# Performance work log

Measured on AMD Instinct MI355X. Metric: run time of the kernel, lower is better.

## Reference

```python
"""Hybrid chunk-causal streaming-encoder trunk (4 layers).

Even layers: one combined input projection feeding two parallel head groups:
  A) differential attention (4 heads, block-causal chunk mask, NoPE)
  B) multi-scale trailing mean-pooling mixer (4 channel groups, windows 2/4/8/16)
whose outputs are concatenated and mapped by one output projection.
Odd layers: gated linear attention (GLA, 4 heads, low-rank forget gate, chunked form).
Every layer: pre-RMSNorm token mixer + residual, pre-RMSNorm squared-ReLU MLP + residual.
Final RMSNorm.

Input  x: (BATCH, SEQ, D_MODEL) float32
Output  : (BATCH, SEQ, D_MODEL)
"""
import math
import jax
import jax.numpy as jnp
from jax import lax

D_MODEL = 1024
BATCH = 4
SEQ = 8192
DEPTH = 4

CHUNK = 64
N_EVEN = (DEPTH + 1) // 2
N_ODD = DEPTH // 2
RMS_EPS = 1e-6

DIFF_HEADS = 4
DIFF_HEAD_DIM = 64
DIFF_V_DIM = 2 * DIFF_HEAD_DIM
DIFF_WIDTH = DIFF_HEADS * DIFF_V_DIM
Q_BLOCK = 128

POOL_WINDOWS = (2, 4, 8, 16)
POOL_GROUPS = len(POOL_WINDOWS)
POOL_WIDTH = D_MODEL // 2
POOL_GROUP_DIM = POOL_WIDTH // POOL_GROUPS
AB_IN_WIDTH = 3 * DIFF_WIDTH + POOL_WIDTH
AB_OUT_IN = DIFF_WIDTH + POOL_WIDTH

GLA_HEADS = 4
GLA_KEY_DIM = D_MODEL // 2
GLA_VAL_DIM = D_MODEL
GLA_HK = GLA_KEY_DIM // GLA_HEADS
GLA_HV = GLA_VAL_DIM // GLA_HEADS
GLA_GATE_RANK = 16
GLA_GATE_TEMP = 16.0
GLA_IN_WIDTH = 2 * GLA_KEY_DIM + 2 * GLA_VAL_DIM + GLA_GATE_RANK

D_FF = 4 * D_MODEL


def _rmsnorm(x, gain):
    xf = x.astype(jnp.float32)
    y = xf * lax.rsqrt(jnp.mean(xf * xf, axis=-1, keepdims=True) + RMS_EPS)
    return (y * gain.astype(jnp.float32)).astype(x.dtype)


def _lambda_init(layer_idx):
    return 0.8 - 0.6 * math.exp(-0.3 * layer_idx)


def _diff_attention(q, k, v, lam_params, subln_gain, layer_idx):
    bsz, seq, _ = q.shape
    q = q.reshape(bsz, seq, DIFF_HEADS, 2, DIFF_HEAD_DIM)
    k = k.reshape(bsz, seq, DIFF_HEADS, 2, DIFF_HEAD_DIM)
    q1 = q[:, :, :, 0].transpose(0, 2, 1, 3)
    q2 = q[:, :, :, 1].transpose(0, 2, 1, 3)
    k1 = k[:, :, :, 0].transpose(0, 2, 1, 3)
    k2 = k[:, :, :, 1].transpose(0, 2, 1, 3)
    v = v.reshape(bsz, seq, DIFF_HEADS, DIFF_V_DIM).transpose(0, 2, 1, 3)
    lam_p = lam_params.astype(jnp.float32)
    lam_init = _lambda_init(layer_idx)
    lam = jnp.exp(jnp.sum(lam_p[0] * lam_p[1])) - jnp.exp(jnp.sum(lam_p[2] * lam_p[3])) + lam_init
    n_blk = seq // Q_BLOCK

    def to_blocks(t):
        return t.reshape(bsz, DIFF_HEADS, n_blk, Q_BLOCK, DIFF_HEAD_DIM).transpose(2, 0, 1, 3, 4)

    key_chunk = jnp.arange(seq) // CHUNK
    scale = DIFF_HEAD_DIM ** -0.5

    def one_block(args):
        q1_b, q2_b, blk = args
        query_chunk = (blk * Q_BLOCK + jnp.arange(Q_BLOCK)) // CHUNK
        mask = key_chunk[None, :] <= query_chunk[:, None]
        s1 = jnp.einsum('bhqd,bhkd->bhqk', q1_b, k1).astype(jnp.float32) * scale
        s2 = jnp.einsum('bhqd,bhkd->bhqk', q2_b, k2).astype(jnp.float32) * scale
        p1 = jax.nn.softmax(jnp.where(mask, s1, -jnp.inf), axis=-1)
        p2 = jax.nn.softmax(jnp.where(mask, s2, -jnp.inf), axis=-1)
        p = p1 - lam * p2
        return jnp.einsum('bhqk,bhkv->bhqv', p.astype(v.dtype), v)

    o = lax.map(one_block, (to_blocks(q1), to_blocks(q2), jnp.arange(n_blk)))
    o = o.transpose(1, 2, 0, 3, 4).reshape(bsz, DIFF_HEADS, seq, DIFF_V_DIM)
    o = _rmsnorm(o, subln_gain) * (1.0 - lam_init)
    return o.transpose(0, 2, 1, 3).reshape(bsz, seq, DIFF_WIDTH)


def _pool_mixer(u, pool_w, pool_scale):
    bsz, seq, _ = u.shape
    u = u.reshape(bsz, seq, POOL_GROUPS, POOL_GROUP_DIM)
    pos = jnp.arange(seq)
    outs = []
    for g, w in enumerate(POOL_WINDOWS):
        ug = u[:, :, g].astype(jnp.float32)
        cs = jnp.cumsum(ug, axis=1)
        lagged = jnp.pad(cs, ((0, 0), (w, 0), (0, 0)))[:, :seq]
        count = jnp.minimum(pos + 1, w).astype(jnp.float32)
        outs.append((cs - lagged) / count[None, :, None] - ug)
    r = jnp.stack(outs, axis=2).astype(u.dtype)
    y = jnp.einsum('bsgc,gcd->bsgd', r, pool_w) * pool_scale.reshape(POOL_GROUPS, POOL_GROUP_DIM)
    return y.reshape(bsz, seq, POOL_WIDTH)


def _gla_mixer(h, w_in, w_gk_up, b_gk, norm_gain, w_out):
    bsz, seq, _ = h.shape
    n_chunk = seq // CHUNK
    proj = h @ w_in
    q, k, v, g_out, gk_low = jnp.split(
        proj,
        [GLA_KEY_DIM, 2 * GLA_KEY_DIM, 2 * GLA_KEY_DIM + GLA_VAL_DIM, 2 * GLA_KEY_DIM + 2 * GLA_VAL_DIM],
        axis=-1)
    log_a = jax.nn.log_sigmoid((gk_low @ w_gk_up + b_gk).astype(jnp.float32)) / GLA_GATE_TEMP

    def to_chunks(t, d):
        return t.reshape(bsz, n_chunk, CHUNK, GLA_HEADS, d).transpose(1, 0, 3, 2, 4)

    qc = to_chunks(q * (GLA_HK ** -0.5), GLA_HK)
    kc = to_chunks(k, GLA_HK)
    vc = to_chunks(v, GLA_HV)
    gc = to_chunks(log_a, GLA_HK)
    causal = jnp.tril(jnp.ones((CHUNK, CHUNK), dtype=bool))

    def step(state, inp):
        qi, ki, vi, gi = inp
        qi = qi.astype(jnp.float32)
        ki = ki.astype(jnp.float32)
        vi = vi.astype(jnp.float32)
        b = jnp.cumsum(gi, axis=2)
        o_inter = jnp.einsum('bhlk,bhkv->bhlv', qi * jnp.exp(b), state)
        diff = b[:, :, :, None, :] - b[:, :, None, :, :]
        decay = jnp.exp(jnp.where(causal[:, :, None], diff, -jnp.inf))
        attn = jnp.einsum('bhijk,bhjk->bhij', qi[:, :, :, None, :] * decay, ki)
        o_intra = jnp.einsum('bhij,bhjv->bhiv', attn, vi)
        b_last = b[:, :, -1:, :]
        new_state = (jnp.exp(b_last[:, :, 0, :])[..., None] * state
                     + jnp.einsum('bhlk,bhlv->bhkv', ki * jnp.exp(b_last - b), vi))
        return new_state, o_inter + o_intra

    state0 = jnp.zeros((bsz, GLA_HEADS, GLA_HK, GLA_HV), jnp.float32)
    _, o = lax.scan(step, state0, (qc, kc, vc, gc))
    o = o.transpose(1, 0, 3, 2, 4).reshape(bsz, seq, GLA_HEADS, GLA_HV).astype(h.dtype)
    gate = jax.nn.silu(g_out).reshape(bsz, seq, GLA_HEADS, GLA_HV)
    o = _rmsnorm(o, norm_gain) * gate
    return o.reshape(bsz, seq, GLA_VAL_DIM) @ w_out


def setup_inputs(seed: int = 0) -> dict:
    key = jax.random.key(seed)
    ks = jax.random.split(key, 17)
    f32 = jnp.float32

    def nrm(k, shape, scale):
        return jax.random.normal(k, shape, f32) * scale

    return {
        'x': nrm(ks[0], (BATCH, SEQ, D_MODEL), 1.0),
        'norm_mix': 1.0 + nrm(ks[1], (DEPTH, D_MODEL), 0.02),
        'norm_ffn': 1.0 + nrm(ks[2], (DEPTH, D_MODEL), 0.02),
        'norm_final': 1.0 + nrm(ks[3], (D_MODEL,), 0.02),
        'ab_w_in': nrm(ks[4], (N_EVEN, D_MODEL, AB_IN_WIDTH), D_MODEL ** -0.5),
        'ab_lambda': nrm(ks[5], (N_EVEN, 4, DIFF_HEAD_DIM), 0.1),
        'ab_subln': 1.0 + nrm(ks[6], (N_EVEN, DIFF_V_DIM), 0.02),
        'pool_w': nrm(ks[7], (N_EVEN, POOL_GROUPS, POOL_GROUP_DIM, POOL_GROUP_DIM), POOL_GROUP_DIM ** -0.5),
        'pool_scale': 1.0 + nrm(ks[8], (N_EVEN, POOL_WIDTH), 0.1),
        'ab_w_out': nrm(ks[9], (N_EVEN, AB_OUT_IN, D_MODEL), AB_OUT_IN ** -0.5),
        'gla_w_in': nrm(ks[10], (N_ODD, D_MODEL, GLA_IN_WIDTH), D_MODEL ** -0.5),
        'gla_w_gk_up': nrm(ks[11], (N_ODD, GLA_GATE_RANK, GLA_KEY_DIM), GLA_GATE_RANK ** -0.5),
        'gla_b_gk': nrm(ks[12], (N_ODD, GLA_KEY_DIM), 0.1),
        'gla_norm': 1.0 + nrm(ks[13], (N_ODD, GLA_HEADS, GLA_HV), 0.02),
        'gla_w_out': nrm(ks[14], (N_ODD, GLA_VAL_DIM, D_MODEL), GLA_VAL_DIM ** -0.5),
        'ffn_w1': nrm(ks[15], (DEPTH, D_MODEL, D_FF), D_MODEL ** -0.5),
        'ffn_w2': nrm(ks[16], (DEPTH, D_FF, D_MODEL), D_FF ** -0.5),
    }


def reference(x, norm_mix, norm_ffn, norm_final, ab_w_in, ab_lambda, ab_subln, pool_w, pool_scale,
              ab_w_out, gla_w_in, gla_w_gk_up, gla_b_gk, gla_norm, gla_w_out, ffn_w1, ffn_w2):
    for i in range(DEPTH):
        h = _rmsnorm(x, norm_mix[i])
        if i % 2 == 0:
            e = i // 2
            proj = h @ ab_w_in[e]
            q, k, v, u = jnp.split(proj, [DIFF_WIDTH, 2 * DIFF_WIDTH, 3 * DIFF_WIDTH], axis=-1)
            a_out = _diff_attention(q, k, v, ab_lambda[e], ab_subln[e], i)
            b_out = _pool_mixer(u, pool_w[e], pool_scale[e])
            x = x + jnp.concatenate([a_out, b_out], axis=-1) @ ab_w_out[e]
        else:
            o = i // 2
            x = x + _gla_mixer(h, gla_w_in[o], gla_w_gk_up[o], gla_b_gk[o], gla_norm[o], gla_w_out[o])
        h = _rmsnorm(x, norm_ffn[i])
        x = x + jnp.square(jax.nn.relu(h @ ffn_w1[i])) @ ffn_w2[i]
    return _rmsnorm(x, norm_final)
```

## Files before the change

### kernel.hip

```cpp
#include <hip/hip_runtime.h>
#include <hip/hip_cooperative_groups.h>
#include <cstdio>
#include <cstdint>
namespace cg = cooperative_groups;
namespace pg8 {
#define PG8_LAS __attribute__((address_space(3)))
typedef unsigned short bf16_t;
typedef short bf16x8 __attribute__((ext_vector_type(8)));
typedef float f32x4 __attribute__((ext_vector_type(4)));
typedef unsigned u32x4 __attribute__((ext_vector_type(4)));
constexpr int BM = 256, BK = 64, HALF = 128, HTB = HALF * BK * 2  , STAGE_BYTES = 8 * HTB, NXCD = 8, WGM = 8;

__host__ __device__ __forceinline__ int lds_byte(int r, int c) { const int st = (r >> 4) * 2 + (c >> 5), rr = r & 15, cc = c & 31, ob = rr * 64 + cc * 2; return st * 1024 + (ob ^ (((ob >> 9) & 1) << 5)); }
__host__ __device__ __forceinline__ void stage_rc(int b, int& R, int& C) { const int st = b / 1024, sb = b % 1024, swz = sb ^ (((sb >> 9) & 1) << 5); R = (st >> 1) * 16 + swz / 64; C = (st & 1) * 32 + (swz % 64) / 2; }
__host__ __device__ __forceinline__ int perm32(int rho) { const int n = rho >> 4, i = rho & 15; return 8 * (i >> 2) + 4 * n + (i & 3); }

struct Unit { int pm, pn; };
struct Gemm { const bf16_t* A; const bf16_t* Bt; int M, N, K; };

struct StaticOrder {
    int nM, nN, nwg, G, c;
    __host__ __device__ void init(int M, int N, int G_, int c_) { nM = M / BM; nN = N / BM; nwg = nM * nN; G = G_; c = c_; }
    __host__ __device__ bool next(int i, Unit& u) const {
        const long L = (long)i * G + c; if (L >= nwg) return false;
// ... 90 lines not shown
            PG8_WAIT_L(8); PG8_BAR; PG8_WAIT_L(0); PG8_MMA(0, 0, At, B0); PG8_BAR; PG8_SCHED;
            PG8_LDB(B1, 1, 1); PG8_STAGE(PG8_SB(1, 0), b3, voffB);
            PG8_BAR; PG8_WAIT_L(0); PG8_MMA(0, 1, At, B1); PG8_BAR;
            PG8_LDA(At, 1, 1); PG8_STAGE(PG8_SA(1, 0), a3, voffA);
            PG8_BAR; PG8_WAIT_L(0); PG8_MMA(1, 0, At, B0); PG8_BAR; PG8_SCHED;
            PG8_STAGE(PG8_SB(1, 1), b3 + hstep, voffB);
            PG8_WAIT_V(6); PG8_BAR; PG8_MMA(1, 1, At, B1); PG8_BAR;
            }
        }
        if constexpr (ALIGN_EPI) { if (wr == 0) PG8_BAR; }
        if constexpr (!Epi::AFTER_DRAIN) { E(acc, cur, wr, wc, fr, fq); S.done(cur); }
        if (!has_next) break;
#pragma unroll
        for (int a = 0; a < 2; ++a)
#pragma unroll
            for (int b = 0; b < 2; ++b)
#pragma unroll
                for (int m = 0; m < 4; ++m)
#pragma unroll
                    for (int n = 0; n < 2; ++n) acc[a][b][m][n] = (f32x4){0.f, 0.f, 0.f, 0.f};
        cur = nxt; cA = nA; cB = nB; ++ui;
        if constexpr (ALIGN_EPI) { if (wr == 1) PG8_BAR; }
    }
    PG8_WAIT_V(0);
    if constexpr (!ALIGN_EPI) { if (wr == 0) PG8_BAR; }
    PG8_BAR;
    if constexpr (Epi::AFTER_DRAIN) { E.fused(acc, cur, wr, wc, fr, fq, lds, wid, lane); S.done(cur); }
#undef PG8_SA
#undef PG8_SB
#undef PG8_STAGE
#undef PG8_LDA
#undef PG8_LDB
#undef PG8_MMA
#undef PG8_WAIT_V
#undef PG8_WAIT_L
#undef PG8_BAR
#undef PG8_SCHED
}
}

#define LAS __attribute__((address_space(3)))
#define GAS __attribute__((address_space(1)))
typedef unsigned short bf16;
typedef short bf16x8 __attribute__((ext_vector_type(8)));
typedef float f32x4 __attribute__((ext_vector_type(4)));
typedef float f32x16 __attribute__((ext_vector_type(16)));
typedef unsigned u32x4 __attribute__((ext_vector_type(4)));
typedef unsigned u32x2 __attribute__((ext_vector_type(2)));
typedef short v4i16_t __attribute__((ext_vector_type(4)));
typedef float f32x2_t __attribute__((ext_vector_type(2)));
typedef __bf16 bf16x2_t __attribute__((ext_vector_type(2)));

constexpr int T_TOK = 32768, DM = 1024, SEQ = 8192, DFF = 4096;
constexpr int AB_N = 2048, GLA_N = 3088, GLA_NP = 3584;
constexpr float RMS_EPS = 1e-6f;
constexpr float QK_C2 = 0.125f * 1.4426950408889634f;
constexpr size_t MiB = 1u << 20;
constexpr size_t WS_WAB_IN = 0, WS_WAB_OUT = 8 * MiB, WS_WGLA_IN = 12 * MiB, WS_WGLA_OUT = 26 * MiB, WS_W1 = 30 * MiB, WS_W2 = 62 * MiB;
constexpr size_t WS_SSQ = 480 * MiB  , WS_DEC = 95 * MiB, WS_XB = 96 * MiB, WS_CAT = 160 * MiB, WS_R = 224 * MiB;
constexpr size_t WS_STASH = WS_R + 128 * MiB, WS_UHI = WS_R + 208 * MiB, WS_END = 496 * MiB;
constexpr size_t WS_CTL = 94 * MiB, CTL_BYTES = 16384;
constexpr int LDS_BYTES = 147456, LDS_BARST = 131072 + 1024;
constexpr int NSTEPS = 26;

__device__ __forceinline__ unsigned f2bf(float f) { unsigned u = __builtin_bit_cast(unsigned, f); return (u + 0x7fffu + ((u >> 16) & 1u)) >> 16; }
__device__ __forceinline__ unsigned pk2(float lo, float hi) { f32x2_t v = {lo, hi}; bf16x2_t b = __builtin_convertvector(v, bf16x2_t); return __builtin_bit_cast(unsigned, b); }
__device__ __forceinline__ float bf2f(unsigned short u) { return __builtin_bit_cast(float, (unsigned)u << 16); }
__device__ __forceinline__ float bflo(unsigned u) { return __builtin_bit_cast(float, u << 16); }
__device__ __forceinline__ float bfhi(unsigned u) { return __builtin_bit_cast(float, u & 0xffff0000u); }
__device__ __forceinline__ int crow(int r, int hi) { return (r & 3) + 8 * (r >> 2) + 4 * hi; }
__device__ __forceinline__ bf16x8 pack8(float a0, float a1, float a2, float a3, float a4, float a5, float a6, float a7) {
    u32x4 w; w.x = pk2(a0, a1); w.y = pk2(a2, a3); w.z = pk2(a4, a5); w.w = pk2(a6, a7); return __builtin_bit_cast(bf16x8, w);
}
__device__ __forceinline__ v4i16_t trrd(const LAS unsigned char* p) { return __builtin_amdgcn_ds_read_tr16_b64_v4i16((LAS v4i16_t*)p); }
__device__ __forceinline__ bf16x8 cat44(v4i16_t lo, v4i16_t hi) { return (bf16x8){lo[0], lo[1], lo[2], lo[3], hi[0], hi[1], hi[2], hi[3]}; }
template <class T> __device__ __forceinline__ T gld(const T* p) { return *(const GAS T*)p; }
template <class T> __device__ __forceinline__ void gst(T* p, T v) { *(GAS T*)p = v; }
#define MFMA32(a, b, c) __builtin_amdgcn_mfma_f32_32x32x16_bf16((a), (b), (c), 0, 0, 0)


__device__ __forceinline__ int otid() { int t = threadIdx.x; asm volatile("" : "+v"(t)); return t; }
template <class P> __device__ __forceinline__ P* optr(P* p) { asm volatile("" : "+s"(p)); return p; }
struct EpiX {
    static constexpr bool PERM = true, AFTER_DRAIN = false;
    int mode;
    bf16* O; int ldc;
    const float* ssq_in;
    const float* base; float* xout; float* ssq_out;
    __device__ __forceinline__ void operator()(const pg8::f32x4 (&acc)[2][2][4][2], const pg8::Unit& u, int wr, int wc, int fr, int fq) const {
        const int row0 = u.pm * 256 + wr * 64 + fr, col0 = u.pn * 256 + wc * 32 + 8 * fq;
        if (mode != 2) {
            const int lane = fq * 16 + fr;
            float rsv[2];
#pragma unroll
            for (int j = 0; j < 2; ++j) {
                const float* sp = ssq_in + (size_t)(u.pm * 256 + wr * 64 + j * 128 + lane) * 16;
                const f32x4 q0 = *(const GAS f32x4*)(sp), q1 = *(const GAS f32x4*)(sp + 4), q2 = *(const GAS f32x4*)(sp + 8), q3 = *(const GAS f32x4*)(sp + 12);
                const float tot = (((q0[0] + q0[1]) + (q0[2] + q0[3])) + ((q1[0] + q1[1]) + (q1[2] + q1[3]))) + (((q2[0] + q2[1]) + (q2[2] + q2[3])) + ((q3[0] + q3[1]) + (q3[2] + q3[3])));
                rsv[j] = rsqrtf(tot * (1.0f / 1024.0f) + RMS_EPS);
            }
#pragma unroll
            for (int ai = 0; ai < 2; ++ai)
#pragma unroll
                for (int m = 0; m < 4; ++m) {
                    const int row = row0 + ai * 128 + m * 16;
                    const float rs = __shfl(rsv[ai], m * 16 + fr);
#pragma unroll
                    for (int bj = 0; bj < 2; ++bj) {
                        f32x4 v0 = acc[ai][bj][m][0] * rs, v1 = acc[ai][bj][m][1] * rs;
                        if (mode == 1) {
#pragma unroll
                            for (int i = 0; i < 4; ++i) { float a = fmaxf(v0[i], 0.f), b = fmaxf(v1[i], 0.f); v0[i] = a * a; v1[i] = b * b; }
                        }
                        u32x4 w; w.x = pk2(v0[0], v0[1]); w.y = pk2(v0[2], v0[3]); w.z = pk2(v1[0], v1[1]); w.w = pk2(v1[2], v1[3]);
// ... 8 lines not shown
                for (int m = 0; m < 4; ++m)
#pragma unroll
                    for (int bj = 0; bj < 2; ++bj) bb[m][bj] = *(const GAS u32x4*)(O + (size_t)(row0 + ai * 128 + m * 16) * 1024 + col0 + bj * 128);
#pragma unroll
                for (int m = 0; m < 4; ++m) {
                    const int row = row0 + ai * 128 + m * 16;
                    float ss = 0.f;
#pragma unroll
                    for (int bj = 0; bj < 2; ++bj) {
                        const size_t off = (size_t)row * 1024 + col0 + bj * 128;
                        const u32x4 b = bb[m][bj];
                        const f32x4 x0 = (f32x4){bflo(b.x), bfhi(b.x), bflo(b.y), bfhi(b.y)} + acc[ai][bj][m][0];
                        const f32x4 x1 = (f32x4){bflo(b.z), bfhi(b.z), bflo(b.w), bfhi(b.w)} + acc[ai][bj][m][1];
                        u32x4 w; w.x = pk2(x0[0], x0[1]); w.y = pk2(x0[2], x0[3]); w.z = pk2(x1[0], x1[1]); w.w = pk2(x1[2], x1[3]);
                        *(GAS u32x4*)(O + off) = w;
                        ss += (x0[0] * x0[0] + x0[1] * x0[1]) + (x0[2] * x0[2] + x0[3] * x0[3]) + (x1[0] * x1[0] + x1[1] * x1[1]) + (x1[2] * x1[2] + x1[3] * x1[3]);
                    }
                    ss += __shfl_xor(ss, 16); ss += __shfl_xor(ss, 32);
                    if (fq == 0) *(GAS float*)(ssq_out + (size_t)row * 16 + u.pn * 4 + wc) = ss;
                }
                asm volatile("" ::: "memory");
            }
        }
    }
};

struct Args { const float* in[17]; float* out; unsigned char* ws; int ph_lo, ph_hi; };

__device__ __forceinline__ void transpose_item(const float* __restrict__ W, int ldw, int nvalid, const float* __restrict__ gain, float qscale, int nq,
                                               bf16* __restrict__ WT, int ldt, int k0, int n0, LAS float* scr, int lane) {
    const int cq = 4 * (lane & 7), nc = n0 + cq;
    f32x4 v[8];
#pragma unroll
    for (int j = 0; j < 8; ++j) {
        const float* src = W + (size_t)(k0 + 8 * j + (lane >> 3)) * ldw + nc;
        if (nc + 3 < nvalid) v[j] = __builtin_nontemporal_load((const GAS f32x4*)src);
        else { v[j] = (f32x4){0.f, 0.f, 0.f, 0.f};
#pragma unroll
            for (int e = 0; e < 4; ++e) if (nc + e < nvalid) v[j][e] = *(const GAS float*)(src + e); }
    }
#pragma unroll
    for (int j = 0; j < 8; ++j) {
        const int kk = 8 * j + (lane >> 3);
        const float gsc = gain ? *(const GAS float*)(gain + k0 + kk) : 1.0f;
#pragma unroll
        for (int e = 0; e < 4; ++e) scr[kk * 33 + cq + e] = v[j][e] * gsc * ((nc + e < nq) ? qscale : 1.0f);
    }
    asm volatile("s_waitcnt lgkmcnt(0)" ::: "memory");
    const int c = lane & 7;
#pragma unroll
    for (int j = 0; j < 4; ++j) {
        const int nn = (lane >> 3) + 8 * j; const LAS float* s = scr + (8 * c) * 33 + nn;
        u32x4 o; o.x = pk2(s[0 * 33], s[1 * 33]); o.y = pk2(s[2 * 33], s[3 * 33]); o.z = pk2(s[4 * 33], s[5 * 33]); o.w = pk2(s[6 * 33], s[7 * 33]);
        *(u32x4*)(WT + (size_t)(n0 + nn) * ldt + k0 + 8 * c) = o;
    }
    asm volatile("s_waitcnt lgkmcnt(0)" ::: "memory");
}

__device__ __forceinline__ float wave_sum(float v) {
#pragma unroll
    for (int o = 1; o < 64; o <<= 1) v += __shfl_xor(v, o);
    return v;
}

__device__ __forceinline__ void prologue(const Args& a, LAS unsigned char* lds) {
    const int tid = otid(), lane = tid & 63, wave = __builtin_amdgcn_readfirstlane(tid >> 6);
    const int gw = blockIdx.x * 8 + wave, NGW = gridDim.x * 8;
    const int gt = blockIdx.x * 512 + tid, NGT = gridDim.x * 512;
    unsigned char* ws = optr(a.ws);
    LAS float* scr = (LAS float*)(lds + wave * 16384);
    const float* norm_mix = a.in[1]; const float* norm_ffn = a.in[2];
    constexpr int I0 = 2048, I1 = 512, I2 = 3072, I3 = 1024, I4 = 8192, I5 = 8192;
    for (int it = gw; it < I0 + I1 + I2 + I3 + I4 + I5; it += NGW) {
        int r = it;
        if (r < I0) { const int e = r >> 10, q = r & 1023, kb = q >> 6, nb = q & 63;
            transpose_item(a.in[4] + (size_t)e * 1024 * 2048, 2048, 2048, norm_mix + (2 * e) * 1024, QK_C2, 512, (bf16*)(ws + WS_WAB_IN) + (size_t)e * 2048 * 1024, 1024, kb * 64, nb * 32, scr, lane); continue; }
        r -= I0;
        if (r < I1) { const int e = r >> 8, q = r & 255, kb = q >> 5, nb = q & 31;
            transpose_item(a.in[9] + (size_t)e * 1024 * 1024, 1024, 1024, nullptr, 1.f, 0, (bf16*)(ws + WS_WAB_OUT) + (size_t)e * 1024 * 1024, 1024, kb * 64, nb * 32, scr, lane); continue; }
        r -= I1;
        if (r < I2) { const int o = r / 1536, q = r % 1536, kb = q / 96, nb = q % 96;
            transpose_item(a.in[10] + (size_t)o * 1024 * GLA_N, GLA_N, GLA_N, norm_mix + (2 * o + 1) * 1024, 1.f, 0, (bf16*)(ws + WS_WGLA_IN) + (size_t)o * GLA_NP * 1024, 1024, kb * 64, nb * 32, scr, lane); continue; }
        r -= I2;
        if (r < I3) { const int o = r >> 9, q = r & 511, kb = q >> 5, nb = q & 31;
            transpose_item(a.in[14] + (size_t)o * 1024 * 1024, 1024, 1024, nullptr, 1.f, 0, (bf16*)(ws + WS_WGLA_OUT) + (size_t)o * 1024 * 1024, 1024, kb * 64, nb * 32, scr, lane); continue; }
        r -= I3;
        if (r < I4) { const int l = r >> 11, q = r & 2047, kb = q >> 7, nb = q & 127;
            transpose_item(a.in[15] + (size_t)l * 1024 * 4096, 4096, 4096, norm_ffn + l * 1024, 1.f, 0, (bf16*)(ws + WS_W1) + (size_t)l * 4096 * 1024, 1024, kb * 64, nb * 32, scr, lane); continue; }
        r -= I4;
        { const int l = r >> 11, q = r & 2047, kb = q >> 5, nb = q & 31;
            transpose_item(a.in[16] + (size_t)l * 4096 * 1024, 1024, 1024, nullptr, 1.f, 0, (bf16*)(ws + WS_W2) + (size_t)l * 1024 * 4096, 4096, kb * 64, nb * 32, scr, lane); }
    }
    for (int i = gt; i < 131072; i += NGT) {
        const int iw = __builtin_amdgcn_readfirstlane(i >> 7);
        const int o = iw >> 9, n = iw & 511, k0 = (i & 127) * 8;
        const float* wup = a.in[11] + (size_t)o * 16 * 512 + n;
        const float* win = a.in[10] + (size_t)o * 1024 * GLA_N + (size_t)k0 * GLA_N + 3072;
        const float* gn = norm_mix + (2 * o + 1) * 1024 + k0;
        float acc[8];
#pragma unroll
        for (int j = 0; j < 8; ++j) {
            float sacc = 0.f;
#pragma unroll
            for (int r4 = 0; r4 < 4; ++r4) { const f32x4 w = *(const GAS f32x4*)(win + (size_t)j * GLA_N + 4 * r4);
                sacc += w[0] * wup[(4 * r4) * 512] + w[1] * wup[(4 * r4 + 1) * 512] + w[2] * wup[(4 * r4 + 2) * 512] + w[3] * wup[(4 * r4 + 3) * 512]; }
            acc[j] = sacc * gn[j];
        }
        u32x4 ov; ov.x = pk2(acc[0], acc[1]); ov.y = pk2(acc[2], acc[3]); ov.z = pk2(acc[4], acc[5]); ov.w = pk2(acc[6], acc[7]);
        *(u32x4*)((bf16*)(ws + WS_WGLA_IN) + (size_t)o * GLA_NP * 1024 + (size_t)(3072 + n) * 1024 + k0) = ov;
    }
    for (int i = gt; i < 131072; i += NGT) {
        const int iw = __builtin_amdgcn_readfirstlane(i >> 10);
        const int e = iw >> 6, g = (iw >> 4) & 3, c8 = iw & 15, n = i & 1023;
        const float* pw = a.in[7] + ((size_t)(e * 4 + g) * 128 + c8 * 8) * 128;
        const float* sc = a.in[8] + e * 512 + g * 128;
        const float* wo = a.in[9] + (size_t)e * 1024 * 1024 + (size_t)(512 + g * 128) * 1024 + n;
        float acc[8] = {0.f, 0.f, 0.f, 0.f, 0.f, 0.f, 0.f, 0.f};
        for (int d0 = 0; d0 < 128; d0 += 16) {
            float w[16];
#pragma unroll
            for (int dd = 0; dd < 16; ++dd) w[dd] = *(const GAS float*)(wo + (size_t)(d0 + dd) * 1024);
#pragma unroll
            for (int dd = 0; dd < 16; ++dd) { const float ws_ = w[dd] * sc[d0 + dd];
#pragma unroll
                for (int j = 0; j < 8; ++j) acc[j] += pw[j * 128 + d0 + dd] * ws_; }
        }
        u32x4 o; o.x = pk2(acc[0], acc[1]); o.y = pk2(acc[2], acc[3]); o.z = pk2(acc[4], acc[5]); o.w = pk2(acc[6], acc[7]);
        *(u32x4*)((bf16*)(ws + WS_WAB_OUT) + (size_t)e * 1024 * 1024 + (size_t)n * 1024 + 512 + g * 128 + c8 * 8) = o;
    }
    float* ssq = (float*)(ws + WS_SSQ);
    for (int m = gw * 2; m < T_TOK; m += NGW * 2) {
        f32x4 v[2][4];
#pragma unroll
        for (int rr = 0; rr < 2; ++rr)
#pragma unroll
            for (int j = 0; j < 4; ++j) v[rr][j] = __builtin_nontemporal_load((const GAS f32x4*)(a.in[0] + (size_t)(m + rr) * 1024) + lane + 64 * j);
#pragma unroll
        for (int rr = 0; rr < 2; ++rr) {
            float s = 0.f;
            unsigned long long* o8 = (unsigned long long*)((bf16*)(ws + WS_XB) + (size_t)(m + rr) * 1024) + lane;
#pragma unroll
            for (int j = 0; j < 4; ++j) { const f32x4 q = v[rr][j]; s += (q.x * q.x + q.y * q.y) + (q.z * q.z + q.w * q.w);
                o8[64 * j] = (unsigned long long)pk2(q.x, q.y) | ((unsigned long long)pk2(q.z, q.w) << 32); }
            s = wave_sum(s);
            if (lane < 16) ssq[(size_t)(m + rr) * 16 + lane] = (lane == 0) ? s : 0.f;
        }
    }
}

__device__ __forceinline__ void final_norm(const Args& a) {
    const int tid = otid(), lane = tid & 63, wave = tid >> 6;
    const int gw = blockIdx.x * 8 + wave, NGW = gridDim.x * 8;
    const f32x4* gn = (const f32x4*)optr(a.in[3]);
    float* outp = optr(a.out);
    const bf16* xb = (const bf16*)(optr(a.ws) + WS_XB);
    for (int m = gw; m < T_TOK; m += NGW) {
        const u32x4 r0 = gld((const u32x4*)(xb + (size_t)m * 1024 + lane * 16)), r1 = gld((const u32x4*)(xb + (size_t)m * 1024 + lane * 16 + 8));
        float v[16] = {bflo(r0.x), bfhi(r0.x), bflo(r0.y), bfhi(r0.y), bflo(r0.z), bfhi(r0.z), bflo(r0.w), bfhi(r0.w),
                       bflo(r1.x), bfhi(r1.x), bflo(r1.y), bfhi(r1.y), bflo(r1.z), bfhi(r1.z), bflo(r1.w), bfhi(r1.w)};
        float s = 0.f;
#pragma unroll
        for (int j = 0; j < 16; ++j) s += v[j] * v[j];
        const float rs = rsqrtf(wave_sum(s) * (1.0f / 1024.0f) + RMS_EPS);
// ... 175 lines not shown
                    for (int i = 0; i < 4; ++i) { const float d = o1[i] - lamv * O[nb][4 * q + i]; O[nb][4 * q + i] = d; ss += d * d; }
                    asm volatile("" : "+v"(lamv), "+v"(O[nb][4 * q]), "+v"(O[nb][4 * q + 1]), "+v"(O[nb][4 * q + 2]), "+v"(O[nb][4 * q + 3]) :: "memory");
                }
            ss += __shfl_xor(ss, 32);
            float rs = rsqrtf(ss * (1.0f / 128.0f) + RMS_EPS) * oscale;
            bf16* orow = CAT + myrow * 1024 + h * 128;
#pragma unroll
            for (int nb = 0; nb < 4; ++nb)
#pragma unroll
                for (int q = 0; q < 4; ++q) {
                    const int dv = 32 * nb + 8 * q + 4 * hi;
                    const f32x4 gsub = gld((const f32x4*)(subln + dv));
                    u32x2 w; w.x = pk2(O[nb][4 * q] * rs * gsub[0], O[nb][4 * q + 1] * rs * gsub[1]); w.y = pk2(O[nb][4 * q + 2] * rs * gsub[2], O[nb][4 * q + 3] * rs * gsub[3]);
                    asm volatile("" : "+v"(rs), "+v"(w.x), "+v"(w.y));
                    gst((u32x2*)(orow + dv), w);
                }
        }
    }
}

__device__ __forceinline__ void attn_phase(const Args& a, LAS unsigned char* lds, int layer) {
    const int e = layer >> 1;
    unsigned char* wsl = optr(a.ws);
    const bf16* PROJ = (const bf16*)(wsl + WS_R); bf16* CAT = (bf16*)(wsl + WS_CAT);
    pool_phase(PROJ, CAT);
    const float* lp = a.in[5] + e * 256;
    float d1 = 0.f, d2 = 0.f;
    for (int i = 0; i < 64; ++i) { d1 += lp[i] * lp[64 + i]; d2 += lp[128 + i] * lp[192 + i]; }
    const float lam_init = 0.8f - 0.6f * expf(-0.3f * (float)layer);
    const float lam = expf(d1) - expf(d2) + lam_init;
    const float* subln = a.in[6] + e * 128;
    f32x4* stash_base = (f32x4*)(wsl + WS_STASH);
    int ord = 0;
    for (int pi = blockIdx.x; pi < 256; pi += gridDim.x, ++ord) {
        const int xcd = pi & 7, loc = pi >> 3, bh = xcd * 2 + (loc >> 4), j = loc & 15;
        const int b = bh >> 2, h = bh & 3;
        f32x4* st = stash_base + ((size_t)pi * 2) * 8192;
#pragma nounroll
        for (int u2 = 0; u2 < 2; ++u2) attn_unit(lds, PROJ, CAT, st + u2 * 8192, b, h, u2 ? j : 31 - j, lam, subln, 1.0f - lam_init);
    }
}

constexpr int GL_GKL = 0, GL_TOT = 4096, GL_SSQ = 6144, GL_V = 8192, GL_VP = 576, GL_A = GL_V + 64 * GL_VP  ;
constexpr int GL_KHP = 144, GL_QP = 272, GL_KT = GL_A + 64 * GL_QP, GL_QR = GL_KT + 64 * GL_QP  , GL_KR = GL_QR + 16384  ;
static_assert(GL_KR + 16384 <= 131072, "GLA LDS map");

__device__ __forceinline__ void gla_stage(LAS unsigned char* lds, const bf16* __restrict__ PROJ, size_t tok0, int h, int tid, bool with_q) {
#pragma unroll
    for (int i = 0; i < 2; ++i) {
        const int c = tid + 512 * i, row = c >> 4, ch = c & 15;
        *(LAS u32x4*)(lds + GL_KR + row * 256 + ch * 16) = gld((const u32x4*)(PROJ + (tok0 + row) * GLA_NP + 512 + h * 128 + ch * 8));
        if (with_q) *(LAS u32x4*)(lds + GL_QR + row * 256 + ch * 16) = gld((const u32x4*)(PROJ + (tok0 + row) * GLA_NP + h * 128 + ch * 8));
    }
#pragma unroll
    for (int i = 0; i < 2; ++i) {
        const int c = tid + 512 * i, row = c >> 4, ch = c & 15;
        *(LAS u32x4*)(lds + GL_A + row * 256 + ch * 16) = gld((const u32x4*)(PROJ + (tok0 + row) * GLA_NP + 3072 + h * 128 + ch * 8));
    }
#pragma unroll
    for (int i = 0; i < 4; ++i) {
        const int c = tid + 512 * i, row = c >> 5, ch = c & 31;
        const u32x4 v = *(const u32x4*)(PROJ + (tok0 + row) * GLA_NP + 1024 + h * 256 + ch * 8);
        *(LAS u32x4*)(lds + GL_V + row * GL_VP + ch * 16) = v;
    }
}
__device__ __forceinline__ void gla_gate(LAS unsigned char* lds, const float* __restrict__ bgk, int h, int kd, int part, float (&bpre)[16], float& blast) {
    const LAS unsigned short* gk = (const LAS unsigned short*)(lds + GL_A) + (16 * part) * 128 + kd;
    LAS float* tot = (LAS float*)(lds + GL_TOT);
    const float bias = bgk[h * 128 + kd];
    float run = 0.f;
#pragma unroll
    for (int i = 0; i < 16; ++i) {
        const float x = bf2f(gk[i * 128]) + bias;
        const float ls = fminf(x, 0.f) - __logf(1.0f + __expf(-fabsf(x)));
        run += ls * (1.0f / 16.0f); bpre[i] = run;
    }
    tot[part * 128 + kd] = run;
    __syncthreads();
    float off = 0.f, all = 0.f;
#pragma unroll
    for (int p = 0; p < 4; ++p) { const float v = tot[p * 128 + kd]; all += v; if (p < part) off += v; }
#pragma unroll
    for (int i = 0; i < 16; ++i) bpre[i] += off;
    blast = all;
}
__device__ __forceinline__ bf16* gla_ubase(unsigned char* ob, int unit) {
    return (bf16*)ob + (size_t)unit * 32768;
}

__device__ __forceinline__ void gla_g1(const Args& a, LAS unsigned char* lds, int o) {
    const int tid = otid(), lane = tid & 63, wid = __builtin_amdgcn_readfirstlane(tid >> 6), r32 = lane & 31, hi = lane >> 5;
    const int kd = tid & 127, part = tid >> 7;
    unsigned char* wsl = optr(a.ws); unsigned char* outl = (unsigned char*)optr(a.out);
    const bf16* PROJ = (const bf16*)(wsl + WS_R);
    const float* bgk = a.in[12] + o * 512;
    float* DEC = (float*)(wsl + WS_DEC);
    for (int unit = blockIdx.x; unit < 2048; unit += gridDim.x) {
        const int c = unit & 127, h = (unit >> 7) & 3, b = unit >> 9;
        const size_t tok0 = (size_t)b * SEQ + (size_t)c * 64;
        gla_stage(lds, PROJ, tok0, h, tid, false);
        __syncthreads();
        float bpre[16], blast;
        gla_gate(lds, bgk, h, kd, part, bpre, blast);
        {
            const LAS unsigned short* kp = (const LAS unsigned short*)(lds + GL_KR + (16 * part) * 256) + kd;
            float kv[16];
#pragma unroll
            for (int i = 0; i < 16; ++i) kv[i] = bf2f(kp[i * 128]) * __expf(blast - bpre[i]);
            u32x4 w0, w1;
            w0.x = pk2(kv[0], kv[1]); w0.y = pk2(kv[2], kv[3]); w0.z = pk2(kv[4], kv[5]); w0.w = pk2(kv[6], kv[7]);
            w1.x = pk2(kv[8], kv[9]); w1.y = pk2(kv[10], kv[11]); w1.z = pk2(kv[12], kv[13]); w1.w = pk2(kv[14], kv[15]);
            LAS unsigned char* dst = lds + GL_A + kd * GL_KHP + part * 32;
            *(LAS u32x4*)dst = w0; *(LAS u32x4*)(dst + 16) = w1;
            if (part == 0) DEC[(size_t)unit * 128 + kd] = __expf(blast);
        }
        __syncthreads();
        bf16* ub = gla_ubase(outl, unit);
        const LAS unsigned char* vbp = lds + GL_V + (8 * hi + ((lane >> 2) & 3)) * GL_VP + (32 * wid + 16 * ((lane >> 4) & 1) + 4 * (lane & 3)) * 2;
#pragma unroll
        for (int kb = 0; kb < 4; ++kb) {
            f32x16 acc;
#pragma unroll
            for (int r = 0; r < 16; ++r) acc[r] = 0.f;
#pragma unroll
            for (int s = 0; s < 4; ++s) {
                const bf16x8 af = *(const LAS bf16x8*)(lds + GL_A + (32 * kb + r32) * GL_KHP + (16 * s + 8 * hi) * 2);
                const v4i16_t lo = trrd(vbp + 16 * s * GL_VP), hh = trrd(vbp + 16 * s * GL_VP + 4 * GL_VP);
                acc = MFMA32(af, cat44(lo, hh), acc);
            }
            bf16* up = ub + ((size_t)((kb * 8 + wid) * 2) * 64 + lane) * 8;
            *(bf16x8*)up = pack8(acc[0], acc[1], acc[2], acc[3], acc[4], acc[5], acc[6], acc[7]);
            *(bf16x8*)(up + 512) = pack8(acc[8], acc[9], acc[10], acc[11], acc[12], acc[13], acc[14], acc[15]);
        }
        __syncthreads();
    }
}

__device__ __forceinline__ void gla_g2(const Args& a) {
    unsigned char* wsl = optr(a.ws); unsigned char* outl = (unsigned char*)optr(a.out);
    const float* DEC = (const float*)(wsl + WS_DEC);
    const int tid_g2 = otid();
    if (tid_g2 < 256)
    for (int gt = blockIdx.x * 256 + tid_g2; gt < 65536; gt += gridDim.x * 256) {
        const int bh = gt >> 12, vec = gt & 4095, ln = vec & 63, s2 = (vec >> 6) & 1, kb = vec >> 10, hi = ln >> 5;
        const int kdA = 32 * kb + 16 * s2 + 4 * hi;
        float S[8] = {0.f, 0.f, 0.f, 0.f, 0.f, 0.f, 0.f, 0.f};
        for (int c0 = 0; c0 < 128; c0 += 8) {
            u32x4 uv[8]; f32x4 da[8], db[8];
#pragma unroll
            for (int i = 0; i < 8; ++i) {
                const int unit = bh * 128 + c0 + i;
                uv[i] = *(const u32x4*)(gla_ubase(outl, unit) + (size_t)vec * 8);
                da[i] = *(const f32x4*)(DEC + (size_t)unit * 128 + kdA); db[i] = *(const f32x4*)(DEC + (size_t)unit * 128 + kdA + 8);
            }
#pragma unroll
            for (int i = 0; i < 8; ++i) {
                const int unit = bh * 128 + c0 + i;
                u32x4 o; o.x = pk2(S[0], S[1]); o.y = pk2(S[2], S[3]); o.z = pk2(S[4], S[5]); o.w = pk2(S[6], S[7]);
                *(u32x4*)(gla_ubase(outl, unit) + (size_t)vec * 8) = o;
                S[0] = S[0] * da[i][0] + bflo(uv[i].x); S[1] = S[1] * da[i][1] + bfhi(uv[i].x); S[2] = S[2] * da[i][2] + bflo(uv[i].y); S[3] = S[3] * da[i][3] + bfhi(uv[i].y);
                S[4] = S[4] * db[i][0] + bflo(uv[i].z); S[5] = S[5] * db[i][1] + bfhi(uv[i].z); S[6] = S[6] * db[i][2] + bflo(uv[i].w); S[7] = S[7] * db[i][3] + bfhi(uv[i].w);
            }
        }
    }
}

__device__ __forceinline__ void gla_g3(const Args& a, LAS unsigned char* lds, int o) {
    const int tid = otid(), lane = tid & 63, wid = __builtin_amdgcn_readfirstlane(tid >> 6), r32 = lane & 31, hi = lane >> 5;
    const int kd = tid & 127, part = tid >> 7;
    unsigned char* wsl = optr(a.ws); unsigned char* outl = (unsigned char*)optr(a.out);
    const bf16* PROJ = (const bf16*)(wsl + WS_R); bf16* GO = (bf16*)(wsl + WS_CAT);
    const float* bgk = a.in[12] + o * 512;
    const float* gnorm = a.in[13] + o * 1024;
    LAS float* ssq = (LAS float*)(lds + GL_SSQ);
    for (int unit = blockIdx.x; unit < 2048; unit += gridDim.x) {
        const int c = unit & 127, h = (unit >> 7) & 3, b = unit >> 9;
        const size_t tok0 = (size_t)b * SEQ + (size_t)c * 64;
        gla_stage(lds, PROJ, tok0, h, tid, true);
        bf16x8 sfr[4][2]; u32x2 gvr[2][4];
        {
            const bf16* sb0 = gla_ubase(outl, unit);
#pragma unroll
            for (int kb = 0; kb < 4; ++kb)
#pragma unroll
                for (int s2 = 0; s2 < 2; ++s2) sfr[kb][s2] = gld((const bf16x8*)(sb0 + ((size_t)((kb * 8 + wid) * 2 + s2) * 64 + lane) * 8));
#pragma unroll
            for (int ib = 0; ib < 2; ++ib)
#pragma unroll
                for (int q = 0; q < 4; ++q) gvr[ib][q] = gld((const u32x2*)(PROJ + (tok0 + 32 * ib + r32) * GLA_NP + 2048 + h * 256 + 32 * wid + 8 * q + 4 * hi));
        }
        __syncthreads();
        float bpre[16], blast;
        gla_gate(lds, bgk, h, kd, part, bpre, blast);
        {
            const LAS unsigned short* qp = (const LAS unsigned short*)(lds + GL_QR + (16 * part) * 256) + kd;
            const LAS unsigned short* kp = (const LAS unsigned short*)(lds + GL_KR + (16 * part) * 256) + kd;
#pragma unroll
            for (int i = 0; i < 16; ++i) {
                const float qv = bf2f(qp[i * 128]) * 0.08838834764831845f * __expf(bpre[i]);
                const float kv = bf2f(kp[i * 128]) * __expf(-bpre[i]);
                const unsigned pqk = pk2(qv, kv);
                *(LAS unsigned short*)(lds + GL_A + (16 * part + i) * GL_QP + kd * 2) = (unsigned short)(pqk & 0xffffu);
                *(LAS unsigned short*)(lds + GL_KT + (16 * part + i) * GL_QP + kd * 2) = (unsigned short)(pqk >> 16);
            }
        }
        __syncthreads();
        bf16x8 pf[3][2];
#pragma unroll
        for (int blk = 0; blk < 3; ++blk) {
            const int jb = (blk == 2) ? 1 : 0, ib = (blk >= 1) ? 1 : 0;
            f32x16 x;
#pragma unroll
            for (int r = 0; r < 16; ++r) x[r] = 0.f;
#pragma unroll
            for (int ks = 0; ks < 8; ++ks) {
                const bf16x8 af = *(const LAS bf16x8*)(lds + GL_KT + (32 * jb + r32) * GL_QP + (16 * ks + 8 * hi) * 2);
                const bf16x8 bq = *(const LAS bf16x8*)(lds + GL_A + (32 * ib + r32) * GL_QP + (16 * ks + 8 * hi) * 2);
                x = MFMA32(af, bq, x);
            }
            if (jb == ib) {
#pragma unroll
                for (int r = 0; r < 16; ++r) if (crow(r, hi) > r32) x[r] = 0.f;
            }
            pf[blk][0] = pack8(x[0], x[1], x[2], x[3], x[4], x[5], x[6], x[7]);
            pf[blk][1] = pack8(x[8], x[9], x[10], x[11], x[12], x[13], x[14], x[15]);
        }
        f32x16 oa[2];
#pragma unroll
        for (int r = 0; r < 16; ++r) { oa[0][r] = 0.f; oa[1][r] = 0.f; }
        const bf16* sb = gla_ubase(outl, unit);
#pragma unroll
        for (int kb = 0; kb < 4; ++kb)
#pragma unroll
            for (int s2 = 0; s2 < 2; ++s2) {
                const bf16x8 sf = sfr[kb][s2];
#pragma unroll
                for (int ib = 0; ib < 2; ++ib) {
                    const LAS unsigned char* qa = lds + GL_A + (32 * ib + r32) * GL_QP + (32 * kb + 16 * s2 + 4 * hi) * 2;
                    const u32x2 lo = *(const LAS u32x2*)qa, hh = *(const LAS u32x2*)(qa + 16);
                    const u32x4 qq = {lo.x, lo.y, hh.x, hh.y};
                    oa[ib] = MFMA32(sf, __builtin_bit_cast(bf16x8, qq), oa[ib]);
                }
            }
        const LAS unsigned char* vbp = lds + GL_V + (4 * hi + ((lane >> 2) & 3)) * GL_VP + (32 * wid + 16 * ((lane >> 4) & 1) + 4 * (lane & 3)) * 2;
#pragma unroll
        for (int blk = 0; blk < 3; ++blk) {
            const int jb = (blk == 2) ? 1 : 0, ib = (blk >= 1) ? 1 : 0;
#pragma unroll
            for (int s2 = 0; s2 < 2; ++s2) {
                const v4i16_t lo = trrd(vbp + (32 * jb + 16 * s2) * GL_VP), hh = trrd(vbp + (32 * jb + 16 * s2 + 8) * GL_VP);
                oa[ib] = MFMA32(cat44(lo, hh), pf[blk][s2], oa[ib]);
            }
        }
        float ss0 = 0.f, ss1 = 0.f;
#pragma unroll
        for (int r = 0; r < 16; ++r) { ss0 += oa[0][r] * oa[0][r]; ss1 += oa[1][r] * oa[1][r]; }
// ... 198 lines not shown
```

Measured before the change: 4.976 ms.

## Compute GLA gate up-projection in-kernel via MFMA instead of folding into input weights

Stops precomposing the low-rank gate up-projection into the GLA input projection. The input projection now emits only the 16-wide low-rank gate activations, so its padded width shrinks from 3584 to 3328. The full 512-wide gate is rebuilt per chunk with a small MFMA against a transposed bf16 copy of the up-projection weights, which cuts GEMM work and projection traffic. It also switches the prologue weight-transpose stores to nontemporal stores, and adds an extra barrier plus an LDS pass per chunk in the gate computation.

```diff
diff --git a/kernel.hip b/kernel.hip
--- a/kernel.hip
+++ b/kernel.hip
@@ -166,14 +166,14 @@
 typedef __bf16 bf16x2_t __attribute__((ext_vector_type(2)));
 
 constexpr int T_TOK = 32768, DM = 1024, SEQ = 8192, DFF = 4096;
-constexpr int AB_N = 2048, GLA_N = 3088, GLA_NP = 3584;
+constexpr int AB_N = 2048, GLA_N = 3088, GLA_NP = 3328;
 constexpr float RMS_EPS = 1e-6f;
 constexpr float QK_C2 = 0.125f * 1.4426950408889634f;
 constexpr size_t MiB = 1u << 20;
-constexpr size_t WS_WAB_IN = 0, WS_WAB_OUT = 8 * MiB, WS_WGLA_IN = 12 * MiB, WS_WGLA_OUT = 26 * MiB, WS_W1 = 30 * MiB, WS_W2 = 62 * MiB;
+constexpr size_t WS_WAB_IN = 0, WS_WAB_OUT = 8 * MiB, WS_WGLA_IN = 12 * MiB, WS_WGLA_OUT = 25 * MiB, WS_W1 = 29 * MiB, WS_W2 = 61 * MiB;
 constexpr size_t WS_SSQ = 480 * MiB  , WS_DEC = 95 * MiB, WS_XB = 96 * MiB, WS_CAT = 160 * MiB, WS_R = 224 * MiB;
 constexpr size_t WS_STASH = WS_R + 128 * MiB, WS_UHI = WS_R + 208 * MiB, WS_END = 496 * MiB;
-constexpr size_t WS_CTL = 94 * MiB, CTL_BYTES = 16384;
+constexpr size_t WS_CTL = 93 * MiB, CTL_BYTES = 16384, WS_WUPT = 93 * MiB + 65536;
 constexpr int LDS_BYTES = 147456, LDS_BARST = 131072 + 1024;
 constexpr int NSTEPS = 26;
 
@@ -288,7 +288,7 @@
     for (int j = 0; j < 4; ++j) {
         const int nn = (lane >> 3) + 8 * j; const LAS float* s = scr + (8 * c) * 33 + nn;
         u32x4 o; o.x = pk2(s[0 * 33], s[1 * 33]); o.y = pk2(s[2 * 33], s[3 * 33]); o.z = pk2(s[4 * 33], s[5 * 33]); o.w = pk2(s[6 * 33], s[7 * 33]);
-        *(u32x4*)(WT + (size_t)(n0 + nn) * ldt + k0 + 8 * c) = o;
+        __builtin_nontemporal_store(o, (GAS u32x4*)(WT + (size_t)(n0 + nn) * ldt + k0 + 8 * c));
     }
     asm volatile("s_waitcnt lgkmcnt(0)" ::: "memory");
 }
@@ -306,7 +306,7 @@
     unsigned char* ws = optr(a.ws);
     LAS float* scr = (LAS float*)(lds + wave * 16384);
     const float* norm_mix = a.in[1]; const float* norm_ffn = a.in[2];
-    constexpr int I0 = 2048, I1 = 512, I2 = 3072, I3 = 1024, I4 = 8192, I5 = 8192;
+    constexpr int I0 = 2048, I1 = 512, I2 = 3104, I3 = 1024, I4 = 8192, I5 = 8192;
     for (int it = gw; it < I0 + I1 + I2 + I3 + I4 + I5; it += NGW) {
         int r = it;
         if (r < I0) { const int e = r >> 10, q = r & 1023, kb = q >> 6, nb = q & 63;
@@ -315,7 +315,7 @@
         if (r < I1) { const int e = r >> 8, q = r & 255, kb = q >> 5, nb = q & 31;
             transpose_item(a.in[9] + (size_t)e * 1024 * 1024, 1024, 1024, nullptr, 1.f, 0, (bf16*)(ws + WS_WAB_OUT) + (size_t)e * 1024 * 1024, 1024, kb * 64, nb * 32, scr, lane); continue; }
         r -= I1;
-        if (r < I2) { const int o = r / 1536, q = r % 1536, kb = q / 96, nb = q % 96;
+        if (r < I2) { const int o = r / 1552, q = r % 1552, kb = q / 97, nb = q % 97;
             transpose_item(a.in[10] + (size_t)o * 1024 * GLA_N, GLA_N, GLA_N, norm_mix + (2 * o + 1) * 1024, 1.f, 0, (bf16*)(ws + WS_WGLA_IN) + (size_t)o * GLA_NP * 1024, 1024, kb * 64, nb * 32, scr, lane); continue; }
         r -= I2;
         if (r < I3) { const int o = r >> 9, q = r & 511, kb = q >> 5, nb = q & 31;
@@ -327,24 +327,10 @@
         { const int l = r >> 11, q = r & 2047, kb = q >> 5, nb = q & 31;
             transpose_item(a.in[16] + (size_t)l * 4096 * 1024, 1024, 1024, nullptr, 1.f, 0, (bf16*)(ws + WS_W2) + (size_t)l * 1024 * 4096, 4096, kb * 64, nb * 32, scr, lane); }
     }
-    for (int i = gt; i < 131072; i += NGT) {
-        const int iw = __builtin_amdgcn_readfirstlane(i >> 7);
-        const int o = iw >> 9, n = iw & 511, k0 = (i & 127) * 8;
-        const float* wup = a.in[11] + (size_t)o * 16 * 512 + n;
-        const float* win = a.in[10] + (size_t)o * 1024 * GLA_N + (size_t)k0 * GLA_N + 3072;
-        const float* gn = norm_mix + (2 * o + 1) * 1024 + k0;
-        float acc[8];
-#pragma unroll
-        for (int j = 0; j < 8; ++j) {
-            float sacc = 0.f;
-#pragma unroll
-            for (int r4 = 0; r4 < 4; ++r4) { const f32x4 w = *(const GAS f32x4*)(win + (size_t)j * GLA_N + 4 * r4);
-                sacc += w[0] * wup[(4 * r4) * 512] + w[1] * wup[(4 * r4 + 1) * 512] + w[2] * wup[(4 * r4 + 2) * 512] + w[3] * wup[(4 * r4 + 3) * 512]; }
-            acc[j] = sacc * gn[j];
-        }
-        u32x4 ov; ov.x = pk2(acc[0], acc[1]); ov.y = pk2(acc[2], acc[3]); ov.z = pk2(acc[4], acc[5]); ov.w = pk2(acc[6], acc[7]);
-        *(u32x4*)((bf16*)(ws + WS_WGLA_IN) + (size_t)o * GLA_NP * 1024 + (size_t)(3072 + n) * 1024 + k0) = ov;
-    }
+    for (int i = gt; i < 2 * 224 * 128; i += NGT) { const int o = i / (224 * 128), q = i % (224 * 128); unsigned zz; asm volatile("v_mov_b32 %0, 0" : "=v"(zz));
+        *(u32x4*)((bf16*)(ws + WS_WGLA_IN) + (size_t)o * GLA_NP * 1024 + (size_t)3104 * 1024 + (size_t)q * 8) = (u32x4){zz, zz, zz, zz}; }
+    for (int i = gt; i < 2 * 512 * 16; i += NGT) { const int o = i >> 13, n = (i >> 4) & 511, r = i & 15;
+        ((bf16*)(ws + WS_WUPT))[i] = (bf16)f2bf(a.in[11][(size_t)o * 16 * 512 + r * 512 + n]); }
     for (int i = gt; i < 131072; i += NGT) {
         const int iw = __builtin_amdgcn_readfirstlane(i >> 10);
         const int e = iw >> 6, g = (iw >> 4) & 3, c8 = iw & 15, n = i & 1023;
@@ -626,10 +612,10 @@
         *(LAS u32x4*)(lds + GL_KR + row * 256 + ch * 16) = gld((const u32x4*)(PROJ + (tok0 + row) * GLA_NP + 512 + h * 128 + ch * 8));
         if (with_q) *(LAS u32x4*)(lds + GL_QR + row * 256 + ch * 16) = gld((const u32x4*)(PROJ + (tok0 + row) * GLA_NP + h * 128 + ch * 8));
     }
-#pragma unroll
-    for (int i = 0; i < 2; ++i) {
-        const int c = tid + 512 * i, row = c >> 4, ch = c & 15;
-        *(LAS u32x4*)(lds + GL_A + row * 256 + ch * 16) = gld((const u32x4*)(PROJ + (tok0 + row) * GLA_NP + 3072 + h * 128 + ch * 8));
+    if (tid < 128) {
+        const int row = tid >> 1, half = tid & 1;
+        const u32x4 v = *(const u32x4*)(PROJ + (tok0 + row) * GLA_NP + 3072 + half * 8);
+        *(LAS u32x4*)(lds + GL_GKL + row * 32 + half * 16) = v;
     }
 #pragma unroll
     for (int i = 0; i < 4; ++i) {
@@ -638,17 +624,29 @@
         *(LAS u32x4*)(lds + GL_V + row * GL_VP + ch * 16) = v;
     }
 }
-__device__ __forceinline__ void gla_gate(LAS unsigned char* lds, const float* __restrict__ bgk, int h, int kd, int part, float (&bpre)[16], float& blast) {
-    const LAS unsigned short* gk = (const LAS unsigned short*)(lds + GL_A) + (16 * part) * 128 + kd;
+__device__ __forceinline__ void gla_gate(LAS unsigned char* lds, const bf16* __restrict__ wupT, const float* __restrict__ bgk, int h, int kd, int part, int tid, float (&bpre)[16], float& blast) {
+    const int lane = tid & 63, wid = __builtin_amdgcn_readfirstlane(tid >> 6), r32 = lane & 31, hi = lane >> 5, tb = wid >> 2, kb = wid & 3;
+    LAS float* L = (LAS float*)(lds + GL_A);
+    {
+        const bf16x8 af = *(const LAS bf16x8*)(lds + GL_GKL + (32 * tb + r32) * 32 + hi * 16);
+        const bf16x8 bfr = gld((const bf16x8*)(wupT + (size_t)(h * 128 + 32 * kb + r32) * 16 + hi * 8));
+        f32x16 acc;
+#pragma unroll
+        for (int r = 0; r < 16; ++r) acc[r] = 0.f;
+        acc = MFMA32(af, bfr, acc);
+        const float bias = bgk[h * 128 + 32 * kb + r32];
+#pragma unroll
+        for (int r = 0; r < 16; ++r) {
+            const float x = acc[r] + bias;
+            const float ls = fminf(x, 0.f) - __logf(1.0f + __expf(-fabsf(x)));
+            L[(32 * tb + crow(r, hi)) * 128 + 32 * kb + r32] = ls * (1.0f / 16.0f);
+        }
+    }
+    __syncthreads();
     LAS float* tot = (LAS float*)(lds + GL_TOT);
-    const float bias = bgk[h * 128 + kd];
     float run = 0.f;
 #pragma unroll
-    for (int i = 0; i < 16; ++i) {
-        const float x = bf2f(gk[i * 128]) + bias;
-        const float ls = fminf(x, 0.f) - __logf(1.0f + __expf(-fabsf(x)));
-        run += ls * (1.0f / 16.0f); bpre[i] = run;
-    }
+    for (int i = 0; i < 16; ++i) { run += L[(16 * part + i) * 128 + kd]; bpre[i] = run; }
     tot[part * 128 + kd] = run;
     __syncthreads();
     float off = 0.f, all = 0.f;
@@ -667,7 +665,7 @@
     const int kd = tid & 127, part = tid >> 7;
     unsigned char* wsl = optr(a.ws); unsigned char* outl = (unsigned char*)optr(a.out);
     const bf16* PROJ = (const bf16*)(wsl + WS_R);
-    const float* bgk = a.in[12] + o * 512;
+    const bf16* wupT = (const bf16*)(wsl + WS_WUPT) + (size_t)o * 512 * 16; const float* bgk = a.in[12] + o * 512;
     float* DEC = (float*)(wsl + WS_DEC);
     for (int unit = blockIdx.x; unit < 2048; unit += gridDim.x) {
         const int c = unit & 127, h = (unit >> 7) & 3, b = unit >> 9;
@@ -675,7 +673,7 @@
         gla_stage(lds, PROJ, tok0, h, tid, false);
         __syncthreads();
         float bpre[16], blast;
-        gla_gate(lds, bgk, h, kd, part, bpre, blast);
+        gla_gate(lds, wupT, bgk, h, kd, part, tid, bpre, blast);
         {
             const LAS unsigned short* kp = (const LAS unsigned short*)(lds + GL_KR + (16 * part) * 256) + kd;
             float kv[16];
@@ -744,7 +742,7 @@
     const int kd = tid & 127, part = tid >> 7;
     unsigned char* wsl = optr(a.ws); unsigned char* outl = (unsigned char*)optr(a.out);
     const bf16* PROJ = (const bf16*)(wsl + WS_R); bf16* GO = (bf16*)(wsl + WS_CAT);
-    const float* bgk = a.in[12] + o * 512;
+    const bf16* wupT = (const bf16*)(wsl + WS_WUPT) + (size_t)o * 512 * 16; const float* bgk = a.in[12] + o * 512;
     const float* gnorm = a.in[13] + o * 1024;
     LAS float* ssq = (LAS float*)(lds + GL_SSQ);
     for (int unit = blockIdx.x; unit < 2048; unit += gridDim.x) {
@@ -765,7 +763,7 @@
         }
         __syncthreads();
         float bpre[16], blast;
-        gla_gate(lds, bgk, h, kd, part, bpre, blast);
+        gla_gate(lds, wupT, bgk, h, kd, part, tid, bpre, blast);
         {
             const LAS unsigned short* qp = (const LAS unsigned short*)(lds + GL_QR + (16 * part) * 256) + kd;
             const LAS unsigned short* kp = (const LAS unsigned short*)(lds + GL_KR + (16 * part) * 256) + kd;
@@ -773,9 +771,8 @@
             for (int i = 0; i < 16; ++i) {
                 const float qv = bf2f(qp[i * 128]) * 0.08838834764831845f * __expf(bpre[i]);
                 const float kv = bf2f(kp[i * 128]) * __expf(-bpre[i]);
-                const unsigned pqk = pk2(qv, kv);
-                *(LAS unsigned short*)(lds + GL_A + (16 * part + i) * GL_QP + kd * 2) = (unsigned short)(pqk & 0xffffu);
-                *(LAS unsigned short*)(lds + GL_KT + (16 * part + i) * GL_QP + kd * 2) = (unsigned short)(pqk >> 16);
+                *(LAS unsigned short*)(lds + GL_A + (16 * part + i) * GL_QP + kd * 2) = (unsigned short)f2bf(qv);
+                *(LAS unsigned short*)(lds + GL_KT + (16 * part + i) * GL_QP + kd * 2) = (unsigned short)f2bf(kv);
             }
         }
         __syncthreads();
```

Result: no change. 4.899 ms, median of 2 (-1.6%).
